# Kernel optimization log

Measured on AMD Instinct MI355X. Metric: run time of the kernel, lower is better.

The kernel has to match this reference:

```python
import jax, jax.numpy as jnp
from jax import lax

D_MODEL = 1024
BATCH = 8
SEQ = 2048
DEPTH = 1
DEC_BATCH = 128
DEC_SEQ = 4
PAST_LEN = 16384

N_META = 16
D_MIX = D_MODEL
D_TM = D_MIX // 2
TM_HEAD = 64
TM_HEADS = D_TM // TM_HEAD
DECAY_RANK = 64
AAA_RANK = 64
GATE_RANK = 128
D_TM_PROJ = 3 * D_TM + DECAY_RANK + AAA_RANK + GATE_RANK
D_LRU = D_MIX - D_TM
LRU_BLOCKS = 8
LRU_BLOCK = D_LRU // LRU_BLOCKS
LRU_CONV_W = 4
LRU_C = 8.0
D_IN_PROJ = D_TM_PROJ + 2 * D_LRU
D_FF = 3 * D_MODEL
FFN_CONV_W = 3
EPS = 1e-6
GN_EPS = 64e-5


def _rms(x, g):
    xf = x.astype(jnp.float32)
    y = xf * lax.rsqrt(jnp.mean(xf * xf, -1, keepdims=True) + EPS)
    return (y * g.astype(jnp.float32)).astype(x.dtype)


def _causal_dwconv(x, buf, w, b):
    width = w.shape[0]
    seq = x.shape[1]
    xc = jnp.concatenate([buf.astype(x.dtype), x], axis=1)
    y = b + xc[:, 0:seq] * w[0]
    for j in range(1, width):
        y = y + xc[:, j:j + seq] * w[j]
    return y.astype(x.dtype), xc[:, seq:]


def _rwkv7(u, shift_buf, s0, mu, w0, w_up, a0, a_up, g_up, k_k, k_a, r_k, gn_g, gn_b):
    f32 = jnp.float32
    bsz, seq = u.shape[0], u.shape[1]
    prev = jnp.concatenate([shift_buf[:, None].astype(u.dtype), u[:, :-1]], axis=1)
    um = (u + (prev - u) * mu).astype(f32)
    cuts = [D_TM, 2 * D_TM, 3 * D_TM, 3 * D_TM + DECAY_RANK, 3 * D_TM + DECAY_RANK + AAA_RANK]
    r, k, v, xw, xa, xg = jnp.split(um, cuts, axis=-1)
    w_log = -jax.nn.softplus(-(w0 + jnp.tanh(xw) @ w_up)) - 0.5
    decay = jnp.exp(-jnp.exp(w_log))
    a = jax.nn.sigmoid(a0 + xa @ a_up)
    g = jax.nn.sigmoid(xg) @ g_up
    kk = k * k_k
    k = k * (1.0 + (a - 1.0) * k_a)
    heads = lambda t: t.astype(f32).reshape(bsz, seq, TM_HEADS, TM_HEAD)
    rh, kh, vh, dh, ah, kkh = map(heads, (r, k, v, decay, a, kk))
    kkh = kkh * lax.rsqrt(jnp.maximum(jnp.sum(kkh * kkh, -1, keepdims=True), 1e-24))

    def step(s, inp):
        r_t, d_t, k_t, v_t, kk_t, a_t = inp
        s_kk = jnp.einsum('bhvk,bhk->bhv', s, kk_t)
        s = (s * d_t[:, :, None, :]
             - s_kk[..., None] * (kk_t * a_t)[:, :, None, :]
             + v_t[..., None] * k_t[:, :, None, :])
        return s, jnp.einsum('bhvk,bhk->bhv', s, r_t)

    xs = tuple(jnp.moveaxis(t, 1, 0) for t in (rh, dh, kh, vh, kkh, ah))
    s_new, ys = lax.scan(step, s0.astype(f32), xs)
    y = jnp.moveaxis(ys, 0, 1)
    mean = jnp.mean(y, -1, keepdims=True)
    var = jnp.mean(jnp.square(y - mean), -1, keepdims=True)
    y = ((y - mean) * lax.rsqrt(var + GN_EPS)).reshape(bsz, seq, D_TM) * gn_g + gn_b
    bonus = (jnp.sum(rh * kh * r_k, -1, keepdims=True) * vh).reshape(bsz, seq, D_TM)
    out = (y + bonus) * g
    return out.astype(u.dtype), u[:, -1], s_new


def _rglru(xb, gate, conv_buf, h0, pos, conv_w, conv_b, wa, ba, wx, bx, lam, out_g):
    f32 = jnp.float32
    bsz, seq = xb.shape[0], xb.shape[1]
    xc, new_buf = _causal_dwconv(xb, conv_buf, conv_w, conv_b)
    xcf = xc.astype(f32)
    blocks = xcf.reshape(bsz, seq, LRU_BLOCKS, LRU_BLOCK)
    r_g = jax.nn.sigmoid(jnp.einsum('blhi,hij->blhj', blocks, wa).reshape(bsz, seq, D_LRU) + ba)
    i_g = jax.nn.sigmoid(jnp.einsum('blhi,hij->blhj', blocks, wx).reshape(bsz, seq, D_LRU) + bx)
    log_a = -LRU_C * r_g * jax.nn.softplus(-lam.astype(f32))
    a = jnp.exp(log_a)
    mult = jnp.where((pos == 0)[None, :, None], 1.0, jnp.sqrt(-jnp.expm1(2.0 * log_a)))
    b = xcf * i_g * mult
    b = b.at[:, 0].add(a[:, 0] * h0.astype(f32))

    def comb(l, r):
        return (l[0] * r[0], r[0] * l[1] + r[1])

    _, h = lax.associative_scan(comb, (a, b), axis=1)
    y = _rms(h * jax.nn.gelu(gate.astype(f32)), out_g)
    return y.astype(xb.dtype), new_buf, h[:, -1]


def _layer(x, pos, tm_shift, tm_wkv, lru_conv, lru_h, ffn_conv, w):
    (norm1_g, w_in, tm_mu, tm_w0, tm_w_up, tm_a0, tm_a_up, tm_g_up, tm_k_k, tm_k_a, tm_r_k,
     tm_gn_g, tm_gn_b, lru_conv_w, lru_conv_b, lru_wa, lru_ba, lru_wx, lru_bx, lru_lambda,
     lru_out_g, w_out, norm2_g, ffn_w_up, ffn_w_gate, ffn_conv_w, ffn_conv_b, ffn_w_down) = w
    xn = _rms(x, norm1_g)
    u = jnp.einsum('bld,de->ble', xn, w_in)
    u_tm, u_lx, u_lg = jnp.split(u, [D_TM_PROJ, D_TM_PROJ + D_LRU], axis=-1)
    y_tm, new_shift, new_wkv = _rwkv7(u_tm, tm_shift, tm_wkv, tm_mu, tm_w0, tm_w_up, tm_a0, tm_a_up,
                                      tm_g_up, tm_k_k, tm_k_a, tm_r_k, tm_gn_g, tm_gn_b)
    y_lru, new_lconv, new_h = _rglru(u_lx, u_lg, lru_conv, lru_h, pos, lru_conv_w, lru_conv_b,
                                     lru_wa, lru_ba, lru_wx, lru_bx, lru_lambda, lru_out_g)
    x = x + jnp.einsum('ble,ed->bld', jnp.concatenate([y_tm, y_lru], axis=-1), w_out)
    xn = _rms(x, norm2_g)
    up = jnp.einsum('bld,df->blf', xn, ffn_w_up)
    upc, new_fconv = _causal_dwconv(up, ffn_conv, ffn_conv_w, ffn_conv_b)
    hid = jax.nn.gelu(upc) * jnp.einsum('bld,df->blf', xn, ffn_w_gate)
    x = x + jnp.einsum('blf,fd->bld', hid, ffn_w_down)
    return x, (new_shift, new_wkv, new_lconv, new_h, new_fconv)


def setup_inputs(seed: int = 0) -> dict:
    key = jax.random.key(seed)
    ks = iter(jax.random.split(key, 48))
    nrm = lambda shape, scale: scale * jax.random.normal(next(ks), shape, jnp.float32)
    uni = lambda shape, lo, hi: jax.random.uniform(next(ks), shape, jnp.float32, lo, hi)
    a_init = uni((DEPTH, D_LRU), 0.9, 0.999) ** (1.0 / LRU_C)
    lam = jnp.log(a_init) - jnp.log1p(-a_init)
    return {
        'x_prompt': nrm((BATCH, SEQ, D_MODEL), 1.0),
        'x_sample': nrm((DEC_BATCH, DEC_SEQ, D_MODEL), 1.0),
        'state_tm_shift': nrm((DEPTH, DEC_BATCH, D_TM_PROJ), 1.0),
        'state_tm_wkv': nrm((DEPTH, DEC_BATCH, TM_HEADS, TM_HEAD, TM_HEAD), 0.1),
        'state_lru_conv': nrm((DEPTH, DEC_BATCH, LRU_CONV_W - 1, D_LRU), 1.0),
        'state_lru_h': nrm((DEPTH, DEC_BATCH, D_LRU), 0.5),
        'state_ffn_conv': nrm((DEPTH, DEC_BATCH, FFN_CONV_W - 1, D_FF), 1.0),
        'meta_tokens': nrm((N_META, D_MODEL), 1.0),
        'norm1_g': 1.0 + nrm((DEPTH, D_MODEL), 0.01),
        'w_in': nrm((DEPTH, D_MODEL, D_IN_PROJ), D_MODEL ** -0.5),
        'tm_mu': uni((DEPTH, D_TM_PROJ), 0.0, 1.0),
        'tm_w0': uni((DEPTH, D_TM), -6.0, 1.0),
        'tm_w_up': nrm((DEPTH, DECAY_RANK, D_TM), 0.1),
        'tm_a0': nrm((DEPTH, D_TM), 0.1),
        'tm_a_up': nrm((DEPTH, AAA_RANK, D_TM), 0.1),
        'tm_g_up': nrm((DEPTH, GATE_RANK, D_TM), GATE_RANK ** -0.5),
        'tm_k_k': 0.85 + nrm((DEPTH, D_TM), 0.02),
        'tm_k_a': 1.0 + nrm((DEPTH, D_TM), 0.02),
        'tm_r_k': nrm((DEPTH, TM_HEADS, TM_HEAD), 0.1),
        'tm_gn_g': 1.0 + nrm((DEPTH, D_TM), 0.01),
        'tm_gn_b': nrm((DEPTH, D_TM), 0.01),
        'lru_conv_w': nrm((DEPTH, LRU_CONV_W, D_LRU), LRU_CONV_W ** -0.5),
        'lru_conv_b': nrm((DEPTH, D_LRU), 0.01),
        'lru_wa': nrm((DEPTH, LRU_BLOCKS, LRU_BLOCK, LRU_BLOCK), LRU_BLOCK ** -0.5),
        'lru_ba': nrm((DEPTH, D_LRU), 0.1),
        'lru_wx': nrm((DEPTH, LRU_BLOCKS, LRU_BLOCK, LRU_BLOCK), LRU_BLOCK ** -0.5),
        'lru_bx': nrm((DEPTH, D_LRU), 0.1),
        'lru_lambda': lam,
        'lru_out_g': 1.0 + nrm((DEPTH, D_LRU), 0.01),
        'w_out': nrm((DEPTH, D_MIX, D_MODEL), D_MIX ** -0.5),
        'norm2_g': 1.0 + nrm((DEPTH, D_MODEL), 0.01),
        'ffn_w_up': nrm((DEPTH, D_MODEL, D_FF), D_MODEL ** -0.5),
        'ffn_w_gate': nrm((DEPTH, D_MODEL, D_FF), D_MODEL ** -0.5),
        'ffn_conv_w': nrm((DEPTH, FFN_CONV_W, D_FF), FFN_CONV_W ** -0.5),
        'ffn_conv_b': nrm((DEPTH, D_FF), 0.01),
        'ffn_w_down': nrm((DEPTH, D_FF, D_MODEL), D_FF ** -0.5),
        'norm_f_g': 1.0 + nrm((D_MODEL,), 0.01),
    }


def reference(x_prompt, x_sample, state_tm_shift, state_tm_wkv, state_lru_conv, state_lru_h,
              state_ffn_conv, meta_tokens, norm1_g, w_in, tm_mu, tm_w0, tm_w_up, tm_a0, tm_a_up,
              tm_g_up, tm_k_k, tm_k_a, tm_r_k, tm_gn_g, tm_gn_b, lru_conv_w, lru_conv_b, lru_wa,
              lru_ba, lru_wx, lru_bx, lru_lambda, lru_out_g, w_out, norm2_g, ffn_w_up, ffn_w_gate,
              ffn_conv_w, ffn_conv_b, ffn_w_down, norm_f_g):
    f32 = jnp.float32
    bsz = x_prompt.shape[0]
    xp = jnp.concatenate(
        [jnp.broadcast_to(meta_tokens[None].astype(x_prompt.dtype), (bsz, N_META, D_MODEL)), x_prompt],
        axis=1)
    xs = x_sample
    pos_p = jnp.arange(xp.shape[1])
    pos_s = PAST_LEN + jnp.arange(xs.shape[1])
    z_shift = jnp.zeros((bsz, D_TM_PROJ), xp.dtype)
    z_wkv = jnp.zeros((bsz, TM_HEADS, TM_HEAD, TM_HEAD), f32)
    z_lconv = jnp.zeros((bsz, LRU_CONV_W - 1, D_LRU), xp.dtype)
    z_h = jnp.zeros((bsz, D_LRU), f32)
    z_fconv = jnp.zeros((bsz, FFN_CONV_W - 1, D_FF), xp.dtype)
    p_states = [[] for _ in range(5)]
    s_states = [[] for _ in range(5)]
    for l in range(DEPTH):
        w = (norm1_g[l], w_in[l], tm_mu[l], tm_w0[l], tm_w_up[l], tm_a0[l], tm_a_up[l], tm_g_up[l],
             tm_k_k[l], tm_k_a[l], tm_r_k[l], tm_gn_g[l], tm_gn_b[l], lru_conv_w[l], lru_conv_b[l],
             lru_wa[l], lru_ba[l], lru_wx[l], lru_bx[l], lru_lambda[l], lru_out_g[l], w_out[l],
             norm2_g[l], ffn_w_up[l], ffn_w_gate[l], ffn_conv_w[l], ffn_conv_b[l], ffn_w_down[l])
        xp, ps = _layer(xp, pos_p, z_shift, z_wkv, z_lconv, z_h, z_fconv, w)
        xs, ss = _layer(xs, pos_s, state_tm_shift[l], state_tm_wkv[l], state_lru_conv[l],
                        state_lru_h[l], state_ffn_conv[l], w)
        for i in range(5):
            p_states[i].append(ps[i])
            s_states[i].append(ss[i])
    y_prompt = _rms(xp, norm_f_g)[:, N_META:]
    y_sample = _rms(xs, norm_f_g)
    p_tm_shift, p_tm_wkv, p_lru_conv, p_lru_h, p_ffn_conv = [jnp.stack(s) for s in p_states]
    s_tm_shift, s_tm_wkv, s_lru_conv, s_lru_h, s_ffn_conv = [jnp.stack(s) for s in s_states]
    return (y_prompt, y_sample, p_tm_shift, p_tm_wkv, p_lru_conv, p_lru_h, p_ffn_conv,
            s_tm_shift, s_tm_wkv, s_lru_conv, s_lru_h, s_ffn_conv)
```

## Files before the change

kernel.hip:

```cpp
#include <hip/hip_runtime.h>
#include <hip/hip_cooperative_groups.h>
#include <cstdio>
#include <cstdint>
#include <cmath>
namespace pg8 {
#define PG8_LAS __attribute__((address_space(3)))
typedef unsigned short bf16_t;
typedef short bf16x8 __attribute__((ext_vector_type(8)));
typedef float f32x4 __attribute__((ext_vector_type(4)));
typedef unsigned u32x4 __attribute__((ext_vector_type(4)));
constexpr int BM = 256, BK = 64, HALF = 128, HTB = HALF * BK * 2  , STAGE_BYTES = 8 * HTB, NXCD = 8, WGM = 8;

__host__ __device__ __forceinline__ int lds_byte(int r, int c) { const int st = (r >> 4) * 2 + (c >> 5), rr = r & 15, cc = c & 31, ob = rr * 64 + cc * 2; return st * 1024 + (ob ^ (((ob >> 9) & 1) << 5)); }
__host__ __device__ __forceinline__ void stage_rc(int b, int& R, int& C) { const int st = b / 1024, sb = b % 1024, swz = sb ^ (((sb >> 9) & 1) << 5); R = (st >> 1) * 16 + swz / 64; C = (st & 1) * 32 + (swz % 64) / 2; }
__host__ __device__ __forceinline__ int perm32(int rho) { const int n = rho >> 4, i = rho & 15; return 8 * (i >> 2) + 4 * n + (i & 3); }

struct Unit { int pm, pn, ko, nt; };
struct Gemm { const bf16_t* A; const bf16_t* Bt; int M, N, K; };

struct StaticOrder {
    int nM, nN, nwg, G, c, ntk;
    __host__ __device__ void init(int M, int N, int G_, int c_, int K_) { nM = M / BM; nN = N / BM; nwg = nM * nN; G = G_; c = c_; ntk = K_ / BK; }
    __host__ __device__ bool next(int i, Unit& u) const {
        const long L = (long)i * G + c; if (L >= nwg) return false;
        int wgid = (int)L; { const int q = nwg / NXCD, r = nwg % NXCD, xcd = wgid % NXCD, off = wgid / NXCD; wgid = (xcd < r ? xcd * (q + 1) : r * (q + 1) + (xcd - r) * q) + off; }
        const int nig = WGM * nN, gid = wgid / nig, fm = gid * WGM, gsz = (nM - fm) < WGM ? (nM - fm) : WGM;
        u.pm = fm + ((wgid % nig) % gsz); u.pn = (wgid % nig) / gsz; u.ko = 0; u.nt = ntk; return true;
    }
    __device__ __forceinline__ void a_ready(const Unit&) const {}
    __device__ __forceinline__ void done(const Unit&) const {}
};

__device__ __forceinline__ unsigned cvt_pk_bf16(float lo, float hi) { unsigned r; asm volatile("v_cvt_pk_bf16_f32 %0, %1, %2" : "=v"(r) : "v"(lo), "v"(hi)); return r; }
typedef float f32x2 __attribute__((ext_vector_type(2)));
template <class Epi, class Sched, bool ALIGN_EPI = false, bool SP2 = false>
__device__ __forceinline__ void gemm_phase(PG8_LAS unsigned char* lds, const Gemm g, const Sched& S, const Epi& E) {
    const int tid = threadIdx.x, wid = __builtin_amdgcn_readfirstlane(tid >> 6), lane = tid & 63, wr = wid >> 2, wc = wid & 3, fr = lane & 15, fq = lane >> 4;
    const int K = g.K;
    unsigned voffA[2], voffB[2];
#pragma unroll
    for (int i = 0; i < 2; ++i) { int R, C; stage_rc(tid * 16 + i * 8192, R, C); const int Rb = Epi::PERM ? ((R & ~31) + perm32(R & 31)) : R;
        voffA[i] = (unsigned)(R * K + C) * 2u; voffB[i] = (unsigned)(Rb * K + C) * 2u; }
    const size_t kstep = (size_t)(BK * 2);
    const size_t hstep = (size_t)HALF * K * 2;
    const size_t tstep = 2 * hstep;
    const unsigned ldsw = (unsigned)wid * 1024u;
    const int aoff = lds_byte(wr * 64 + fr, fq * 8), boff = lds_byte(wc * 32 + fr, fq * 8);
#define PG8_SA(b, h) (((b) * 2 + (h)) * HTB)
#define PG8_SB(b, h) ((4 + (b) * 2 + (h)) * HTB)
#define PG8_STAGE(bufoff, gbase, voff) do { _Pragma("unroll") for (int _i = 0; _i < 2; ++_i) \
        __builtin_amdgcn_global_load_lds((const unsigned*)((const char*)(gbase) + (voff)[_i]), (PG8_LAS unsigned*)(lds + (bufoff) + ldsw + _i * 8192), 16, 0, 0); } while (0)
#define PG8_LDA(dst, b, h) do { _Pragma("unroll") for (int m = 0; m < 4; ++m) _Pragma("unroll") for (int k = 0; k < 2; ++k) dst[m][k] = *(const PG8_LAS bf16x8*)(lds + PG8_SA(b, h) + aoff + m * 2048 + k * 1024); } while (0)
// ... 133 lines not shown
static_assert(WS_SSQ2 + (size_t)MP * 16 * 4 <= WS_WUP, "ssq");
static_assert(WS_HID + (size_t)M_MAIN * DFF * 2 <= 256 * MiB, "hid");
static_assert(WS_U + (size_t)MP * DIN * 2 <= WS_XN, "u");
static_assert(WS_WIN + (size_t)DIN * D * 2 <= WS_LRU, "win");
static_assert(WS_AP + (size_t)MP * 256 * 2 <= WS_XC && WS_XC + (size_t)MP * 512 * 2 <= WS_BA, "ap/xc");
static_assert(WS_GB + (size_t)MP * 1024 * 2 <= 256 * MiB, "gb");
static_assert(WS_REC + (size_t)R_END * 4096 <= WS_LRU && WS_LRU + (size_t)R_END * 2048 <= WS_BA, "rec/lru");
static_assert(WS_Y + (size_t)R_END * 2048 <= 256 * MiB, "y");
constexpr size_t DO_GA = 0, DO_LTOT = (size_t)MP * 1536 * 2, DO_CARRY = DO_LTOT + 513 * 2 * 512 * 4, DO_BON = DO_CARRY + 8 * 64 * 512 * 4, DO_WOUT = O_SFC * 4;
static_assert(DO_BON + (size_t)R_END * 8 * 4 <= O_PSHIFT * 4, "d_out scratch");

struct Args { const float* in[N_IN]; float* out; unsigned char* ws; int ph_lo, ph_hi; };

__device__ __forceinline__ float bf2f(bf16 h) { return __uint_as_float(((unsigned)h) << 16); }
__device__ __forceinline__ unsigned f2bf(float f) { unsigned u = __float_as_uint(f); return (u + 0x7fffu + ((u >> 16) & 1u)) >> 16; }
__device__ __forceinline__ unsigned pk2(float lo, float hi) { return f2bf(lo) | (f2bf(hi) << 16); }
__device__ __forceinline__ float lo16(unsigned w) { return __uint_as_float(w << 16); }
__device__ __forceinline__ float hi16(unsigned w) { return __uint_as_float(w & 0xffff0000u); }
__device__ __forceinline__ float sigm(float x) { return 1.f / (1.f + __expf(-x)); }
__device__ __forceinline__ float softplus_(float z) { return fmaxf(z, 0.f) + log1pf(__expf(-fabsf(z))); }
__device__ __forceinline__ float gelu_tanh(float x) { const float u = 1.5957691216057308f * (x + 0.044715f * x * x * x); return x / (1.f + __expf(-u)); }
__device__ __forceinline__ float tanh_(float x) { const float e = __expf(2.f * x); return 1.f - 2.f / (e + 1.f); }
__device__ __forceinline__ float wave_sum(float v) {
#pragma unroll
    for (int o = 1; o < 64; o <<= 1) v += __shfl_xor(v, o);
    return v;
}
template <int CTRL> __device__ __forceinline__ float dpp_f(float x) { return __int_as_float(__builtin_amdgcn_update_dpp(0, __float_as_int(x), CTRL, 0xF, 0xF, true)); }
__device__ __forceinline__ float allsum16(float x) { x += dpp_f<0xB1>(x); x += dpp_f<0x4E>(x); x += dpp_f<0x141>(x); x += dpp_f<0x140>(x); return x; }

struct RowInfo { int kind, b, t; };
__device__ __forceinline__ RowInfo row_info(int row) {
    RowInfo r;
    if (row < R_SAMPLE) { r.kind = 0; r.b = row >> 11; r.t = (row & 2047) + NMETA; }
    else if (row < R_META) { r.kind = 1; r.b = (row - R_SAMPLE) >> 2; r.t = (row - R_SAMPLE) & 3; }
    else if (row < R_END) { r.kind = 2; r.b = 0; r.t = row - R_META; }
    else { r.kind = 3; r.b = 0; r.t = 0; }
    return r;
}
__device__ __forceinline__ int prompt_row(int b, int t) { return t < NMETA ? R_META + t : b * SEQ + t - NMETA; }
__device__ __forceinline__ int row_back(const RowInfo& ri, int row, int j) {
    const int tt = ri.t - j; if (tt < 0) return -1;
    if (ri.kind == 1) return row - j;
    return prompt_row(ri.b, tt);
}
__device__ __forceinline__ void unpack8(const u32x4 w, float (&f)[8]) {
    f[0] = lo16(w.x); f[1] = hi16(w.x); f[2] = lo16(w.y); f[3] = hi16(w.y); f[4] = lo16(w.z); f[5] = hi16(w.z); f[6] = lo16(w.w); f[7] = hi16(w.w);
}
__device__ __forceinline__ float row_rs(const float* ssq, int row) {
    const f32x4* p = (const f32x4*)(ssq + (size_t)row * 16); const f32x4 a = p[0], b = p[1], c = p[2], d = p[3];
    const float s = ((a.x + a.y) + (a.z + a.w)) + ((b.x + b.y) + (b.z + b.w)) + ((c.x + c.y) + (c.z + c.w)) + ((d.x + d.y) + (d.z + d.w));
    return rsqrtf(s * (1.f / 1024.f) + EPS);
}

#define EPI_ROW(ai, m) (u.pm * 256 + (ai) * 128 + wr * 64 + (m) * 16 + fr)
#define EPI_COL(bj) (u.pn * 256 + (bj) * 128 + wc * 32 + 8 * fq)
struct EpiX1 {
    static constexpr bool PERM = true, AFTER_DRAIN = false;
    const float* xp; const float* xs; const float* meta; float* x1; bf16* x1b; float* ssq;
    __device__ __forceinline__ void operator()(const f32x4 (&acc)[2][2][4][2], const pg8::Unit& u, int wr, int wc, int fr, int fq) const {
#pragma unroll
        for (int ai = 0; ai < 2; ++ai)
#pragma unroll
            for (int m = 0; m < 4; ++m) {
                const int row = EPI_ROW(ai, m);
                const float* res = row < R_SAMPLE ? xp + (size_t)row * D : row < R_META ? xs + (size_t)(row - R_SAMPLE) * D : row < R_END ? meta + (size_t)(row - R_META) * D : nullptr;
                float s = 0.f;
#pragma unroll
                for (int bj = 0; bj < 2; ++bj) {
                    const int col = EPI_COL(bj);
                    f32x4 v0 = acc[ai][bj][m][0], v1 = acc[ai][bj][m][1];
                    if (res) { v0 += *(const f32x4*)(res + col); v1 += *(const f32x4*)(res + col + 4); }
                    if (row < M_MAIN) { *(f32x4*)(x1 + (size_t)row * D + col) = v0; *(f32x4*)(x1 + (size_t)row * D + col + 4) = v1; }
                    u32x4 w; w.x = pk2(v0.x, v0.y); w.y = pk2(v0.z, v0.w); w.z = pk2(v1.x, v1.y); w.w = pk2(v1.z, v1.w);
                    *(u32x4*)(x1b + (size_t)row * D + col) = w;
                    s += (v0.x * v0.x + v0.y * v0.y) + (v0.z * v0.z + v0.w * v0.w) + (v1.x * v1.x + v1.y * v1.y) + (v1.z * v1.z + v1.w * v1.w);
                }
                s += __shfl_xor(s, 16); s += __shfl_xor(s, 32);
                if (fq == 0) ssq[(size_t)row * 16 + u.pn * 4 + wc] = s;
            }
    }
};
struct EpiUp {
    static constexpr bool PERM = true, AFTER_DRAIN = false;
    const float* ssq; bf16* up; float* pffn; float* sffn;
    __device__ __forceinline__ void operator()(const f32x4 (&acc)[2][2][4][2], const pg8::Unit& u, int wr, int wc, int fr, int fq) const {
#pragma unroll
        for (int ai = 0; ai < 2; ++ai)
#pragma unroll
            for (int m = 0; m < 4; ++m) {
                const int row = EPI_ROW(ai, m);
                const float rs = row_rs(ssq, row);
                const RowInfo ri = row_info(row);
                float* st = nullptr;
                if (ri.kind == 0 && ri.t >= TP - 2) st = pffn + ((size_t)ri.b * 2 + (ri.t - (TP - 2))) * DFF;
                else if (ri.kind == 1 && ri.t >= 2) st = sffn + ((size_t)ri.b * 2 + (ri.t - 2)) * DFF;
#pragma unroll
                for (int bj = 0; bj < 2; ++bj) {
                    const int col = EPI_COL(bj);
                    const f32x4 v0 = acc[ai][bj][m][0] * rs, v1 = acc[ai][bj][m][1] * rs;
// ... 166 lines not shown
}

__device__ __forceinline__ void p0_transpose_item(const float* W, int K, int N, bf16* WT, const float* ksc, LAS float* scr, int item, int lane) {
    const int nblk = N / 32, kb = item / nblk, nb = item % nblk, k0 = 64 * kb, n0 = 32 * nb;
#pragma unroll
    for (int i = 0; i < 32; ++i) { const int kk = 2 * i + (lane >> 5); float v = W[(size_t)(k0 + kk) * N + n0 + (lane & 31)]; if (ksc) v *= ksc[k0 + kk]; scr[kk * 33 + (lane & 31)] = v; }
    asm volatile("s_waitcnt lgkmcnt(0)" ::: "memory");
    const int c = lane & 7;
#pragma unroll
    for (int j = 0; j < 4; ++j) { const int n = (lane >> 3) + 8 * j; const LAS float* s = scr + (8 * c) * 33 + n;
        u32x4 o; o.x = pk2(s[0 * 33], s[1 * 33]); o.y = pk2(s[2 * 33], s[3 * 33]); o.z = pk2(s[4 * 33], s[5 * 33]); o.w = pk2(s[6 * 33], s[7 * 33]);
        *(u32x4*)(WT + (size_t)(n0 + n) * K + k0 + 8 * c) = o; }
    asm volatile("s_waitcnt lgkmcnt(0)" ::: "memory");
}
__device__ __forceinline__ void phase_p0(const Args& A, LAS unsigned char* lds, int G) {
    const int tid = threadIdx.x, lane = tid & 63, wave = tid >> 6;
    LAS float* scr = (LAS float*)(lds + wave * 16384);
    const int gw = blockIdx.x * 8 + wave, NGW = G * 8;
    unsigned char* ws = A.ws;
    constexpr int I_IN = 16 * 88, I_OUT = 16 * 32, I_UPI = 16 * 96, I_DN = 48 * 32, NIT = I_IN + I_OUT + 2 * I_UPI + I_DN;
    for (int it = gw; it < NIT; it += NGW) {
        int r = it;
        if (r < I_IN) { p0_transpose_item(A.in[I_WIN], D, DIN, (bf16*)(ws + WS_WIN), nullptr, scr, r, lane); continue; } r -= I_IN;
        if (r < I_OUT) { p0_transpose_item(A.in[I_WOUT], D, D, (bf16*)((unsigned char*)A.out + DO_WOUT), nullptr, scr, r, lane); continue; } r -= I_OUT;
        if (r < I_UPI) { p0_transpose_item(A.in[I_FUP], D, DFF, (bf16*)(ws + WS_WUP), A.in[I_N2G], scr, r, lane); continue; } r -= I_UPI;
        if (r < I_UPI) { p0_transpose_item(A.in[I_FGATE], D, DFF, (bf16*)(ws + WS_WGATE), A.in[I_N2G], scr, r, lane); continue; } r -= I_UPI;
        p0_transpose_item(A.in[I_FDOWN], DFF, D, (bf16*)(ws + WS_WDOWN), nullptr, scr, r, lane);
    }
    const int gt = blockIdx.x * 512 + tid, NGT = G * 512;
    { bf16* BA = (bf16*)(ws + WS_BA); const float* wup = A.in[I_WUP]; const float* aup = A.in[I_AUP]; const float* gup = A.in[I_GUP];
      for (int e = gt; e < 1536 * 256; e += NGT) { const int n = e >> 8, k = e & 255; float v = 0.f;
// ... 4 lines not shown
    { bf16* BB = (bf16*)(ws + WS_BB); const float* wa = A.in[I_LWA]; const float* wx = A.in[I_LWX];
      for (int e = gt; e < 1024 * 512; e += NGT) { const int n = e >> 9, k = e & 511, nn = n & 511, h = nn >> 6, j = nn & 63; float v = 0.f;
          if ((k >> 6) == h) { const float* Wm = n < 512 ? wa : wx; v = Wm[(h * 64 + (k & 63)) * 64 + j]; }
          BB[e] = (bf16)f2bf(v); } }
    bf16* XN = (bf16*)(ws + WS_XN); const float* g1 = A.in[I_N1G];
    for (int row = gw; row < MP; row += NGW) {
        const float* src = row < R_SAMPLE ? A.in[I_XP] + (size_t)row * D : row < R_META ? A.in[I_XS] + (size_t)(row - R_SAMPLE) * D : row < R_END ? A.in[I_META] + (size_t)(row - R_META) * D : nullptr;
        u32x2* o = (u32x2*)(XN + (size_t)row * D);
        if (!src) {
#pragma unroll
            for (int j = 0; j < 4; ++j) o[lane + 64 * j] = (u32x2){0u, 0u};
            continue; }
        f32x4 v[4]; float s = 0.f;
#pragma unroll
        for (int j = 0; j < 4; ++j) { v[j] = ((const f32x4*)src)[lane + 64 * j]; s += (v[j].x * v[j].x + v[j].y * v[j].y) + (v[j].z * v[j].z + v[j].w * v[j].w); }
        const float rs = rsqrtf(wave_sum(s) * (1.f / D) + EPS);
#pragma unroll
        for (int j = 0; j < 4; ++j) { const f32x4 g = ((const f32x4*)g1)[lane + 64 * j];
            o[lane + 64 * j] = (u32x2){pk2(v[j].x * rs * g.x, v[j].y * rs * g.y), pk2(v[j].z * rs * g.z, v[j].w * rs * g.w)}; }
    }
}

__device__ __forceinline__ void phase_e1(const Args& A, int G) {
    const int tid = threadIdx.x, lane = tid & 63, wave = tid >> 6;
    const int gw = blockIdx.x * 8 + wave, NGW = G * 8;
    unsigned char* ws = A.ws;
    const bf16* U = (const bf16*)(ws + WS_U); bf16* AP = (bf16*)(ws + WS_AP); bf16* XC = (bf16*)(ws + WS_XC);
    const float* mu = A.in[I_MU]; const float* sts = A.in[I_STS]; const float* slc = A.in[I_SLC]; const float* lcw = A.in[I_LCW]; const float* lcb = A.in[I_LCB];
    for (int row = gw; row < MP; row += NGW) {
        bf16* ap = AP + (size_t)row * 256; bf16* xc = XC + (size_t)row * 512;
        const RowInfo ri = row_info(row);
        if (ri.kind == 3) { ((u32x2*)ap)[lane] = (u32x2){0u, 0u}; ((u32x4*)xc)[lane] = (u32x4){0u, 0u, 0u, 0u}; continue; }
        const bf16* urow = U + (size_t)row * DIN;
        const int r1 = row_back(ri, row, 1);
        {
            const int c0 = 1536 + 4 * lane;
            const u32x2 uw = *(const u32x2*)(urow + c0);
            float u[4] = {lo16(uw.x), hi16(uw.x), lo16(uw.y), hi16(uw.y)}, p[4];
            if (r1 >= 0) { const u32x2 pw = *(const u32x2*)(U + (size_t)r1 * DIN + c0); p[0] = lo16(pw.x); p[1] = hi16(pw.x); p[2] = lo16(pw.y); p[3] = hi16(pw.y); }
// ... 29 lines not shown
            u32x4 w; w.x = pk2(acc[0], acc[1]); w.y = pk2(acc[2], acc[3]); w.z = pk2(acc[4], acc[5]); w.w = pk2(acc[6], acc[7]);
            ((u32x4*)xc)[lane] = w;
            float* lco = nullptr;
            if (ri.kind == 0 && ri.t >= TP - 3) lco = A.out + O_PLC + ((size_t)ri.b * 3 + (ri.t - (TP - 3))) * 512 + c;
            else if (ri.kind == 1 && ri.t >= 1) lco = A.out + O_SLC + ((size_t)ri.b * 3 + (ri.t - 1)) * 512 + c;
            if (lco) { *(f32x4*)lco = (f32x4){cur[0], cur[1], cur[2], cur[3]}; *(f32x4*)(lco + 4) = (f32x4){cur[4], cur[5], cur[6], cur[7]}; }
        }
        float* sho = nullptr;
        if (ri.kind == 0 && ri.t == TP - 1) sho = A.out + O_PSHIFT + (size_t)ri.b * DTMP;
        else if (ri.kind == 1 && ri.t == DS - 1) sho = A.out + O_SSHIFT + (size_t)ri.b * DTMP;
        if (sho) for (int i = lane; i < DTMP; i += 64) sho[i] = bf2f(urow[i]);
    }
}

__device__ __forceinline__ float sum8(float x) { x += dpp_f<0xB1>(x); x += dpp_f<0x4E>(x); x += dpp_f<0x141>(x); return x; }
__device__ __forceinline__ void ld8f(const float* p, float (&f)[8]) { const f32x4 a = *(const f32x4*)p, b = *(const f32x4*)(p + 4); f[0] = a.x; f[1] = a.y; f[2] = a.z; f[3] = a.w; f[4] = b.x; f[5] = b.y; f[6] = b.z; f[7] = b.w; }
__device__ __forceinline__ u32x4 pack8(const float (&o)[8]) { u32x4 w; w.x = pk2(o[0], o[1]); w.y = pk2(o[2], o[3]); w.z = pk2(o[4], o[5]); w.w = pk2(o[6], o[7]); return w; }
__device__ __forceinline__ void phase_e2(const Args& A, int G) {
    const int tid = threadIdx.x, lane = tid & 63, wave = tid >> 6;
    unsigned char* ws = A.ws;
    const bf16* U = (const bf16*)(ws + WS_U); const bf16* GB = (const bf16*)(ws + WS_GB); const bf16* GA = (const bf16*)((unsigned char*)A.out + DO_GA);
    bf16* REC = (bf16*)(ws + WS_REC); bf16* LRU = (bf16*)(ws + WS_LRU);
    float* LTOT = (float*)((unsigned char*)A.out + DO_LTOT); float* BON = (float*)((unsigned char*)A.out + DO_BON);
    const float* mu = A.in[I_MU]; const float* sts = A.in[I_STS]; const float* slc = A.in[I_SLC]; const float* slh = A.in[I_SLH];
    for (int unit = blockIdx.x; unit < 513 + DB; unit += G) {
        int row0, ntok, kind;
        if (unit < 512) { row0 = unit * 32; ntok = 32; kind = 0; } else if (unit == 512) { row0 = R_META; ntok = 16; kind = 2; } else { row0 = R_SAMPLE + (unit - 513) * 4; ntok = 4; kind = 1; }
        const int c = tid;
        const float sp = softplus_(-A.in[I_LAM][c]);
        const float cw0 = A.in[I_LCW][c], cw1 = A.in[I_LCW][512 + c], cw2 = A.in[I_LCW][1024 + c], cw3 = A.in[I_LCW][1536 + c], cbias = A.in[I_LCB][c];
        const float ba_ = A.in[I_LBA][c], bx_ = A.in[I_LBX][c];
        float l1 = 0.f, l2 = 0.f, l3 = 0.f, H = 0.f, P = 1.f;
        if (kind == 0) { const RowInfo ri0 = row_info(row0);
            l1 = bf2f(U[(size_t)row_back(ri0, row0, 1) * DIN + DTMP + c]); l2 = bf2f(U[(size_t)row_back(ri0, row0, 2) * DIN + DTMP + c]); l3 = bf2f(U[(size_t)row_back(ri0, row0, 3) * DIN + DTMP + c]); }
        else if (kind == 1) { const int b = unit - 513; l3 = slc[((size_t)b * 3 + 0) * 512 + c]; l2 = slc[((size_t)b * 3 + 1) * 512 + c]; l1 = slc[((size_t)b * 3 + 2) * 512 + c]; H = slh[(size_t)b * 512 + c]; }
#pragma unroll 4
        for (int j = 0; j < ntok; ++j) {
            const int row = row0 + j;
            const float l0 = bf2f(U[(size_t)row * DIN + DTMP + c]);
            const float xc = cbias + cw0 * l3 + cw1 * l2 + cw2 * l1 + cw3 * l0;
            l3 = l2; l2 = l1; l1 = l0;
            const float ra = bf2f(GB[(size_t)row * 1024 + c]) + ba_, ix = bf2f(GB[(size_t)row * 1024 + 512 + c]) + bx_;
            const float rg = sigm(ra), ig = sigm(ix);
            const float la = -8.f * rg * sp, a = __expf(la);
            float mult = sqrtf(fmaxf(1.f - __expf(2.f * la), 0.f)); if (kind == 2 && j == 0) mult = 1.f;
            H = a * H + xc * ig * mult; P = P * a;
            LRU[(size_t)row * 1024 + c] = (bf16)f2bf(H); LRU[(size_t)row * 1024 + 512 + c] = (bf16)f2bf(kind == 1 ? 0.f : P);
        }
        if (kind == 1) A.out[O_SLH + (size_t)(unit - 513) * 512 + c] = H;
        else { LTOT[((size_t)unit * 2 + 0) * 512 + c] = P; LTOT[((size_t)unit * 2 + 1) * 512 + c] = H; }
    }
    {
        const int c = 8 * lane, h = lane >> 3, gw = blockIdx.x * 8 + wave, NGW = G * 8;
        float mr[8], mk[8], w0[8], a0[8], kkw[8], kaw[8], rkw[8];
        ld8f(mu + c, mr); ld8f(mu + 512 + c, mk); ld8f(A.in[I_W0] + c, w0); ld8f(A.in[I_A0] + c, a0); ld8f(A.in[I_KK] + c, kkw); ld8f(A.in[I_KA] + c, kaw); ld8f(A.in[I_RK] + c, rkw);
        for (int row = gw; row < R_END; row += NGW) {
            const RowInfo ri = row_info(row); const int r1 = row_back(ri, row, 1);
            const bf16* ur = U + (size_t)row * DIN;
            float u_r[8], u_k[8], p_r[8], p_k[8], wp[8], ap[8];
            unpack8(*(const u32x4*)(ur + c), u_r); unpack8(*(const u32x4*)(ur + 512 + c), u_k);
            unpack8(*(const u32x4*)(GA + (size_t)row * 1536 + c), wp); unpack8(*(const u32x4*)(GA + (size_t)row * 1536 + 512 + c), ap);
            if (r1 >= 0) { unpack8(*(const u32x4*)(U + (size_t)r1 * DIN + c), p_r); unpack8(*(const u32x4*)(U + (size_t)r1 * DIN + 512 + c), p_k); }
            else if (ri.kind == 1) { ld8f(sts + (size_t)ri.b * DTMP + c, p_r); ld8f(sts + (size_t)ri.b * DTMP + 512 + c, p_k); }
            else {
#pragma unroll
                for (int i = 0; i < 8; ++i) { p_r[i] = 0.f; p_k[i] = 0.f; } }
            float av[8], xv[8], kk[8], kp[8], ss = 0.f, bs = 0.f;
#pragma unroll
            for (int i = 0; i < 8; ++i) {
                const float um_r = u_r[i] + (p_r[i] - u_r[i]) * mr[i], um_k = u_k[i] + (p_k[i] - u_k[i]) * mk[i];
                const float z = -(wp[i] + w0[i]);
                const float w_log = -(fmaxf(z, 0.f) + __logf(1.f + __expf(-fabsf(z)))) - 0.5f;
                const float e = __expf(w_log); xv[i] = 1.f - __expf(-e);
                av[i] = sigm(ap[i] + a0[i]);
                kk[i] = um_k * kkw[i]; ss += kk[i] * kk[i];
                kp[i] = um_k * (1.f + (av[i] - 1.f) * kaw[i]);
                bs += um_r * kp[i] * rkw[i];
            }
            ss = sum8(ss); bs = sum8(bs);
            const float rn = rsqrtf(fmaxf(ss, 1e-24f));
#pragma unroll
            for (int i = 0; i < 8; ++i) kk[i] *= rn;
            bf16* rec = REC + ((size_t)row * 8 + h) * 256 + (lane & 7) * 8;
            *(u32x4*)rec = pack8(av); *(u32x4*)(rec + 64) = pack8(xv); *(u32x4*)(rec + 128) = pack8(kk); *(u32x4*)(rec + 192) = pack8(kp);
            if ((lane & 7) == 0) BON[(size_t)row * 8 + h] = bs;
        }
    }
}

struct Raw { bf16 a, x, kk, kp, ur, uv, pr, pv; };
__device__ __forceinline__ void m2_load(Raw (&raw)[8], const bf16* REC, const bf16* U, int b, int h, int t0, int ns, int k, int sub) {
#pragma unroll
    for (int i = 0; i < 8; ++i) {
        const int s = sub + 4 * i;
        raw[i].a = 0; raw[i].x = 0; raw[i].kk = 0; raw[i].kp = 0; raw[i].ur = 0; raw[i].uv = 0; raw[i].pr = 0; raw[i].pv = 0;
// ... 25 lines not shown
    o.kp = *(const LAS f32x4*)(p + 192 + 4 * ks); o.r = *(const LAS f32x4*)(p + 256 + 4 * ks); o.v = p[320 + vrow];
}
__device__ __forceinline__ float dot4(const f32x4 a, const f32x4 b) { f32x2 t = a.xy * b.xy; t = a.zw * b.zw + t; return t.x + t.y; }
__device__ __forceinline__ void scan_step2(f32x4& S, const StepOps& o, float& yp) {
    float d = dot4(S, o.kk);
    d += dpp_f<0xB1>(d); yp += dpp_f<0xB1>(yp); d += dpp_f<0x4E>(d); yp += dpp_f<0x4E>(yp);
    d += dpp_f<0x141>(d); yp += dpp_f<0x141>(yp); d += dpp_f<0x140>(d); yp += dpp_f<0x140>(yp);
    S = S * o.dd + d * o.nka + o.v * o.kp;
}
__device__ __forceinline__ float scan_step(f32x4& S, const StepOps& o) {
    float d = dot4(S, o.kk); d = allsum16(d);
    S = S * o.dd + d * o.nka + o.v * o.kp;
    float y = dot4(S, o.r); return allsum16(y);
}
__device__ __forceinline__ void phase_m2(const Args& A, LAS unsigned char* lds, int G) {
    const int tid = threadIdx.x, lane = tid & 63, wave = tid >> 6;
    unsigned char* ws = A.ws;
    const bf16* U = (const bf16*)(ws + WS_U); const bf16* REC = (const bf16*)(ws + WS_REC); float* Y = (float*)(ws + WS_Y);
    const float* LTOT = (const float*)((unsigned char*)A.out + DO_LTOT); float* CARRY = (float*)((unsigned char*)A.out + DO_CARRY);
    const float* mu = A.in[I_MU];
    for (int b = blockIdx.x; b < NB; b += G) {
        const int c = tid; float carry = LTOT[((size_t)512 * 2 + 1) * 512 + c];
        float Pv[64], Hv[64];
#pragma unroll
        for (int i = 0; i < 64; ++i) { const int un = b * 64 + i; Pv[i] = LTOT[((size_t)un * 2 + 0) * 512 + c]; Hv[i] = LTOT[((size_t)un * 2 + 1) * 512 + c]; }
#pragma unroll
        for (int i = 0; i < 64; ++i) { CARRY[((size_t)b * 64 + i) * 512 + c] = carry; carry = Pv[i] * carry + Hv[i]; }
        A.out[O_PLH + (size_t)b * 512 + c] = carry;
    }
    const int ks = lane & 15, rl = lane >> 4;
    for (int item = blockIdx.x; item < 256; item += G) {
// ... 48 lines not shown
            const u32x2 wr_ = *(const u32x2*)(U + (size_t)row * DIN + h * 64 + 4 * ks);
            const f32x4 ur4 = (f32x4){lo16(wr_.x), hi16(wr_.x), lo16(wr_.y), hi16(wr_.y)};
            const float uv = bf2f(U[(size_t)row * DIN + 1024 + h * 64 + v]);
            f32x4 pr4; float pv;
            if (t > 0) { const u32x2 w = *(const u32x2*)(U + (size_t)(row - 1) * DIN + h * 64 + 4 * ks); pr4 = (f32x4){lo16(w.x), hi16(w.x), lo16(w.y), hi16(w.y)}; pv = bf2f(U[(size_t)(row - 1) * DIN + 1024 + h * 64 + v]); }
            else { pr4 = *(const f32x4*)(sts + (size_t)b * DTMP + h * 64 + 4 * ks); pv = sts[(size_t)b * DTMP + 1024 + h * 64 + v]; }
            o[t].r = ur4 + (pr4 - ur4) * mr4; o[t].v = uv + (pv - uv) * mv; o[t].nka = -(o[t].kk * a4);
        }
#pragma unroll
        for (int t = 0; t < DS; ++t) { const float y = scan_step(S, o[t]); if (ks == 0) Y[(size_t)(R_SAMPLE + 4 * b + t) * 512 + h * 64 + v] = y; }
        *(f32x4*)(A.out + O_SWKV + ((size_t)bh * 64 + v) * 64 + 4 * ks) = S;
    }
}

__device__ __forceinline__ void phase_m3(const Args& A, int G) {
    const int tid = threadIdx.x, lane = tid & 63, wave = tid >> 6;
    const int gw = blockIdx.x * 8 + wave, NGW = G * 8;
    unsigned char* ws = A.ws;
    const bf16* U = (const bf16*)(ws + WS_U); const bf16* GA = (const bf16*)((unsigned char*)A.out + DO_GA); const bf16* LRU = (const bf16*)(ws + WS_LRU);
    const float* Y = (const float*)(ws + WS_Y); const float* CARRY = (const float*)((unsigned char*)A.out + DO_CARRY); const float* BON = (const float*)((unsigned char*)A.out + DO_BON);
    bf16* MIX = (bf16*)(ws + WS_MIX);
    const float* sts = A.in[I_STS];
    const int c = 8 * lane, h = lane >> 3;
    float mv[8], gg[8], gb[8], og[8];
    ld8f(A.in[I_MU] + 1024 + c, mv); ld8f(A.in[I_GNG] + c, gg); ld8f(A.in[I_GNB] + c, gb); ld8f(A.in[I_LOG] + c, og);
    for (int row = gw; row < MP; row += NGW) {
        bf16* mo = MIX + (size_t)row * D;
        const RowInfo ri = row_info(row);
        if (ri.kind == 3) { ((u32x4*)mo)[lane] = (u32x4){0u, 0u, 0u, 0u}; ((u32x4*)mo)[64 + lane] = (u32x4){0u, 0u, 0u, 0u}; continue; }
        const int r1 = row_back(ri, row, 1);
        float y[8], uv[8], pv[8], g[8], hv[8], pp[8], gt[8], cr[8];
// ... 7 lines not shown
        else if (ri.kind == 1) ld8f(sts + (size_t)ri.b * DTMP + 1024 + c, pv);
        else {
#pragma unroll
            for (int i = 0; i < 8; ++i) pv[i] = 0.f; }
        if (ri.kind == 0) ld8f(CARRY + ((size_t)ri.b * 64 + ((row & 2047) >> 5)) * 512 + c, cr);
        else {
#pragma unroll
            for (int i = 0; i < 8; ++i) cr[i] = 0.f; }
        float s = 0.f;
#pragma unroll
        for (int i = 0; i < 8; ++i) s += y[i];
        const float mean = sum8(s) * (1.f / 64.f);
        float q = 0.f;
#pragma unroll
        for (int i = 0; i < 8; ++i) { y[i] -= mean; q += y[i] * y[i]; }
        const float rstd = rsqrtf(sum8(q) * (1.f / 64.f) + GN_EPS);
        float o[8];
#pragma unroll
        for (int i = 0; i < 8; ++i) { const float vv = uv[i] + (pv[i] - uv[i]) * mv[i]; o[i] = (y[i] * rstd * gg[i] + gb[i] + bon * vv) * g[i]; }
        *(u32x4*)(mo + c) = pack8(o);
        float z[8], s2 = 0.f;
#pragma unroll
        for (int i = 0; i < 8; ++i) { z[i] = (hv[i] + pp[i] * cr[i]) * gelu_tanh(gt[i]); s2 += z[i] * z[i]; }
        const float rs = rsqrtf(wave_sum(s2) * (1.f / 512.f) + EPS);
#pragma unroll
        for (int i = 0; i < 8; ++i) o[i] = z[i] * rs * og[i];
        *(u32x4*)(mo + 512 + c) = pack8(o);
    }
}

__device__ __forceinline__ void phase_final(const Args& A, int G) {
    const int tid = threadIdx.x, lane = tid & 63, wave = tid >> 6;
    const int gw = blockIdx.x * 8 + wave, NGW = G * 8;
    const float* gf = A.in[I_NFG];
    f32x4 g[4];
#pragma unroll
    for (int j = 0; j < 4; ++j) g[j] = ((const f32x4*)gf)[lane + 64 * j];
    for (int row = gw; row < M_MAIN; row += NGW) {
        f32x4* p = (f32x4*)(A.out + (size_t)row * D);
        f32x4 v[4]; float s = 0.f;
#pragma unroll
        for (int j = 0; j < 4; ++j) { v[j] = p[lane + 64 * j]; s += (v[j].x * v[j].x + v[j].y * v[j].y) + (v[j].z * v[j].z + v[j].w * v[j].w); }
        const float rs = rsqrtf(wave_sum(s) * (1.f / D) + EPS);
#pragma unroll
        for (int j = 0; j < 4; ++j) p[lane + 64 * j] = v[j] * rs * g[j];
    }
}

namespace cg = cooperative_groups;
__global__ void __launch_bounds__(512, 2) mk_fwd(Args args) {
    extern __shared__ __attribute__((aligned(16))) unsigned char lds_raw[];
    LAS unsigned char* lds = (LAS unsigned char*)lds_raw;
    const int G = gridDim.x, tid = threadIdx.x;
    volatile LAS unsigned* MISC = (volatile LAS unsigned*)(lds + 131072 + 320);
    if (tid < 64) ((LAS unsigned*)(lds + 131072))[tid + 64] = 0u, ((LAS unsigned*)(lds + 131072))[tid] = 0u;
    __syncthreads();
    const int lo = args.ph_lo, hi = args.ph_hi;
    XcdBarrier bar; bar.bar = (unsigned*)(args.ws + WS_CTL) + 4096; bar.x = 0; bar.st = nullptr;
// ... 61 lines not shown
```

Baseline: 1.317 ms.

## Use raw AMDGCN math intrinsics, hardware bf16 convert, and restrict epilogue pointers

Swaps expf, rsqrtf, sqrtf and division for raw amdgcn exp2, rcp, rsq and sqrt intrinsics in the activation and normalization helpers. Packs bf16 through a vector convert, which can lower to the hardware pack instruction, in place of manual integer rounding. Marks the GEMM epilogue pointers __restrict__ and hides threadIdx behind an empty asm. The aim is fewer ALU instructions in elementwise phases and epilogues, at the cost of slightly less accurate transcendentals and possibly different NaN and rounding handling.

```diff
diff --git a/kernel.hip b/kernel.hip
--- a/kernel.hip
+++ b/kernel.hip
@@ -3,6 +3,7 @@
 #include <cstdio>
 #include <cstdint>
 #include <cmath>
+__device__ __forceinline__ int my_tid() { int t = threadIdx.x; asm volatile("" : "+v"(t)); return t; }
 namespace pg8 {
 #define PG8_LAS __attribute__((address_space(3)))
 typedef unsigned short bf16_t;
@@ -35,7 +36,7 @@
 typedef float f32x2 __attribute__((ext_vector_type(2)));
 template <class Epi, class Sched, bool ALIGN_EPI = false, bool SP2 = false>
 __device__ __forceinline__ void gemm_phase(PG8_LAS unsigned char* lds, const Gemm g, const Sched& S, const Epi& E) {
-    const int tid = threadIdx.x, wid = __builtin_amdgcn_readfirstlane(tid >> 6), lane = tid & 63, wr = wid >> 2, wc = wid & 3, fr = lane & 15, fq = lane >> 4;
+    const int tid = my_tid(), wid = __builtin_amdgcn_readfirstlane(tid >> 6), lane = tid & 63, wr = wid >> 2, wc = wid & 3, fr = lane & 15, fq = lane >> 4;
     const int K = g.K;
     unsigned voffA[2], voffB[2];
 #pragma unroll
@@ -199,13 +200,14 @@
 
 __device__ __forceinline__ float bf2f(bf16 h) { return __uint_as_float(((unsigned)h) << 16); }
 __device__ __forceinline__ unsigned f2bf(float f) { unsigned u = __float_as_uint(f); return (u + 0x7fffu + ((u >> 16) & 1u)) >> 16; }
-__device__ __forceinline__ unsigned pk2(float lo, float hi) { return f2bf(lo) | (f2bf(hi) << 16); }
+typedef float f32x2_t __attribute__((ext_vector_type(2))); typedef __bf16 bf16x2_t __attribute__((ext_vector_type(2)));
+__device__ __forceinline__ unsigned pk2(float lo, float hi) { const f32x2_t v = {lo, hi}; const bf16x2_t b = __builtin_convertvector(v, bf16x2_t); return __builtin_bit_cast(unsigned, b); }
 __device__ __forceinline__ float lo16(unsigned w) { return __uint_as_float(w << 16); }
 __device__ __forceinline__ float hi16(unsigned w) { return __uint_as_float(w & 0xffff0000u); }
-__device__ __forceinline__ float sigm(float x) { return 1.f / (1.f + __expf(-x)); }
+__device__ __forceinline__ float sigm(float x) { return __builtin_amdgcn_rcpf(1.f + __builtin_amdgcn_exp2f(-1.4426950409f * x)); }
 __device__ __forceinline__ float softplus_(float z) { return fmaxf(z, 0.f) + log1pf(__expf(-fabsf(z))); }
-__device__ __forceinline__ float gelu_tanh(float x) { const float u = 1.5957691216057308f * (x + 0.044715f * x * x * x); return x / (1.f + __expf(-u)); }
-__device__ __forceinline__ float tanh_(float x) { const float e = __expf(2.f * x); return 1.f - 2.f / (e + 1.f); }
+__device__ __forceinline__ float gelu_tanh(float x) { const float t = x * (-2.3022082f + -0.10294324f * (x * x)); return x * __builtin_amdgcn_rcpf(1.f + __builtin_amdgcn_exp2f(t)); }
+__device__ __forceinline__ float tanh_(float x) { const float e = __builtin_amdgcn_exp2f(2.8853900818f * x); return 1.f - 2.f * __builtin_amdgcn_rcpf(e + 1.f); }
 __device__ __forceinline__ float wave_sum(float v) {
 #pragma unroll
     for (int o = 1; o < 64; o <<= 1) v += __shfl_xor(v, o);
@@ -232,17 +234,19 @@
 __device__ __forceinline__ void unpack8(const u32x4 w, float (&f)[8]) {
     f[0] = lo16(w.x); f[1] = hi16(w.x); f[2] = lo16(w.y); f[3] = hi16(w.y); f[4] = lo16(w.z); f[5] = hi16(w.z); f[6] = lo16(w.w); f[7] = hi16(w.w);
 }
+__device__ __forceinline__ void ld8f(const float* p, float (&f)[8]) { const f32x4 a = *(const f32x4*)p, b = *(const f32x4*)(p + 4); f[0] = a.x; f[1] = a.y; f[2] = a.z; f[3] = a.w; f[4] = b.x; f[5] = b.y; f[6] = b.z; f[7] = b.w; }
+__device__ __forceinline__ u32x4 pack8(const float (&o)[8]) { u32x4 w; w.x = pk2(o[0], o[1]); w.y = pk2(o[2], o[3]); w.z = pk2(o[4], o[5]); w.w = pk2(o[6], o[7]); return w; }
 __device__ __forceinline__ float row_rs(const float* ssq, int row) {
     const f32x4* p = (const f32x4*)(ssq + (size_t)row * 16); const f32x4 a = p[0], b = p[1], c = p[2], d = p[3];
     const float s = ((a.x + a.y) + (a.z + a.w)) + ((b.x + b.y) + (b.z + b.w)) + ((c.x + c.y) + (c.z + c.w)) + ((d.x + d.y) + (d.z + d.w));
-    return rsqrtf(s * (1.f / 1024.f) + EPS);
+    return __builtin_amdgcn_rsqf(s * (1.f / 1024.f) + EPS);
 }
 
 #define EPI_ROW(ai, m) (u.pm * 256 + (ai) * 128 + wr * 64 + (m) * 16 + fr)
 #define EPI_COL(bj) (u.pn * 256 + (bj) * 128 + wc * 32 + 8 * fq)
 struct EpiX1 {
     static constexpr bool PERM = true, AFTER_DRAIN = false;
-    const float* xp; const float* xs; const float* meta; float* x1; bf16* x1b; float* ssq;
+    const float* __restrict__ xp; const float* __restrict__ xs; const float* __restrict__ meta; float* __restrict__ x1; bf16* __restrict__ x1b; float* __restrict__ ssq;
     __device__ __forceinline__ void operator()(const f32x4 (&acc)[2][2][4][2], const pg8::Unit& u, int wr, int wc, int fr, int fq) const {
 #pragma unroll
         for (int ai = 0; ai < 2; ++ai)
@@ -268,7 +272,7 @@
 };
 struct EpiUp {
     static constexpr bool PERM = true, AFTER_DRAIN = false;
-    const float* ssq; bf16* up; float* pffn; float* sffn;
+    const float* __restrict__ ssq; bf16* __restrict__ up; float* __restrict__ pffn; float* __restrict__ sffn;
     __device__ __forceinline__ void operator()(const f32x4 (&acc)[2][2][4][2], const pg8::Unit& u, int wr, int wc, int fr, int fq) const {
 #pragma unroll
         for (int ai = 0; ai < 2; ++ai)
@@ -465,7 +469,7 @@
     asm volatile("s_waitcnt lgkmcnt(0)" ::: "memory");
 }
 __device__ __forceinline__ void phase_p0(const Args& A, LAS unsigned char* lds, int G) {
-    const int tid = threadIdx.x, lane = tid & 63, wave = tid >> 6;
+    const int tid = my_tid(), lane = tid & 63, wave = tid >> 6;
     LAS float* scr = (LAS float*)(lds + wave * 16384);
     const int gw = blockIdx.x * 8 + wave, NGW = G * 8;
     unsigned char* ws = A.ws;
@@ -500,7 +504,7 @@
         f32x4 v[4]; float s = 0.f;
 #pragma unroll
         for (int j = 0; j < 4; ++j) { v[j] = ((const f32x4*)src)[lane + 64 * j]; s += (v[j].x * v[j].x + v[j].y * v[j].y) + (v[j].z * v[j].z + v[j].w * v[j].w); }
-        const float rs = rsqrtf(wave_sum(s) * (1.f / D) + EPS);
+        const float rs = __builtin_amdgcn_rsqf(wave_sum(s) * (1.f / D) + EPS);
 #pragma unroll
         for (int j = 0; j < 4; ++j) { const f32x4 g = ((const f32x4*)g1)[lane + 64 * j];
             o[lane + 64 * j] = (u32x2){pk2(v[j].x * rs * g.x, v[j].y * rs * g.y), pk2(v[j].z * rs * g.z, v[j].w * rs * g.w)}; }
@@ -508,7 +512,7 @@
 }
 
 __device__ __forceinline__ void phase_e1(const Args& A, int G) {
-    const int tid = threadIdx.x, lane = tid & 63, wave = tid >> 6;
+    const int tid = my_tid(), lane = tid & 63, wave = tid >> 6;
     const int gw = blockIdx.x * 8 + wave, NGW = G * 8;
     unsigned char* ws = A.ws;
     const bf16* U = (const bf16*)(ws + WS_U); bf16* AP = (bf16*)(ws + WS_AP); bf16* XC = (bf16*)(ws + WS_XC);
@@ -568,10 +572,8 @@
 }
 
 __device__ __forceinline__ float sum8(float x) { x += dpp_f<0xB1>(x); x += dpp_f<0x4E>(x); x += dpp_f<0x141>(x); return x; }
-__device__ __forceinline__ void ld8f(const float* p, float (&f)[8]) { const f32x4 a = *(const f32x4*)p, b = *(const f32x4*)(p + 4); f[0] = a.x; f[1] = a.y; f[2] = a.z; f[3] = a.w; f[4] = b.x; f[5] = b.y; f[6] = b.z; f[7] = b.w; }
-__device__ __forceinline__ u32x4 pack8(const float (&o)[8]) { u32x4 w; w.x = pk2(o[0], o[1]); w.y = pk2(o[2], o[3]); w.z = pk2(o[4], o[5]); w.w = pk2(o[6], o[7]); return w; }
 __device__ __forceinline__ void phase_e2(const Args& A, int G) {
-    const int tid = threadIdx.x, lane = tid & 63, wave = tid >> 6;
+    const int tid = my_tid(), lane = tid & 63, wave = tid >> 6;
     unsigned char* ws = A.ws;
     const bf16* U = (const bf16*)(ws + WS_U); const bf16* GB = (const bf16*)(ws + WS_GB); const bf16* GA = (const bf16*)((unsigned char*)A.out + DO_GA);
     bf16* REC = (bf16*)(ws + WS_REC); bf16* LRU = (bf16*)(ws + WS_LRU);
@@ -596,8 +598,8 @@
             l3 = l2; l2 = l1; l1 = l0;
             const float ra = bf2f(GB[(size_t)row * 1024 + c]) + ba_, ix = bf2f(GB[(size_t)row * 1024 + 512 + c]) + bx_;
             const float rg = sigm(ra), ig = sigm(ix);
-            const float la = -8.f * rg * sp, a = __expf(la);
-            float mult = sqrtf(fmaxf(1.f - __expf(2.f * la), 0.f)); if (kind == 2 && j == 0) mult = 1.f;
+            const float la = -8.f * rg * sp, a = __builtin_amdgcn_exp2f(1.4426950409f * la);
+            float mult = __builtin_amdgcn_sqrtf(fmaxf(1.f - __builtin_amdgcn_exp2f(2.8853900818f * la), 0.f)); if (kind == 2 && j == 0) mult = 1.f;
             H = a * H + xc * ig * mult; P = P * a;
             LRU[(size_t)row * 1024 + c] = (bf16)f2bf(H); LRU[(size_t)row * 1024 + 512 + c] = (bf16)f2bf(kind == 1 ? 0.f : P);
         }
@@ -625,14 +627,14 @@
                 const float um_r = u_r[i] + (p_r[i] - u_r[i]) * mr[i], um_k = u_k[i] + (p_k[i] - u_k[i]) * mk[i];
                 const float z = -(wp[i] + w0[i]);
                 const float w_log = -(fmaxf(z, 0.f) + __logf(1.f + __expf(-fabsf(z)))) - 0.5f;
-                const float e = __expf(w_log); xv[i] = 1.f - __expf(-e);
+                const float e = __builtin_amdgcn_exp2f(1.4426950409f * w_log); xv[i] = 1.f - __builtin_amdgcn_exp2f(-1.4426950409f * e);
                 av[i] = sigm(ap[i] + a0[i]);
                 kk[i] = um_k * kkw[i]; ss += kk[i] * kk[i];
                 kp[i] = um_k * (1.f + (av[i] - 1.f) * kaw[i]);
                 bs += um_r * kp[i] * rkw[i];
             }
             ss = sum8(ss); bs = sum8(bs);
-            const float rn = rsqrtf(fmaxf(ss, 1e-24f));
+            const float rn = __builtin_amdgcn_rsqf(fmaxf(ss, 1e-24f));
 #pragma unroll
             for (int i = 0; i < 8; ++i) kk[i] *= rn;
             bf16* rec = REC + ((size_t)row * 8 + h) * 256 + (lane & 7) * 8;
@@ -688,7 +690,7 @@
     float y = dot4(S, o.r); return allsum16(y);
 }
 __device__ __forceinline__ void phase_m2(const Args& A, LAS unsigned char* lds, int G) {
-    const int tid = threadIdx.x, lane = tid & 63, wave = tid >> 6;
+    const int tid = my_tid(), lane = tid & 63, wave = tid >> 6;
     unsigned char* ws = A.ws;
     const bf16* U = (const bf16*)(ws + WS_U); const bf16* REC = (const bf16*)(ws + WS_REC); float* Y = (float*)(ws + WS_Y);
     const float* LTOT = (const float*)((unsigned char*)A.out + DO_LTOT); float* CARRY = (float*)((unsigned char*)A.out + DO_CARRY);
@@ -767,7 +769,7 @@
 }
 
 __device__ __forceinline__ void phase_m3(const Args& A, int G) {
-    const int tid = threadIdx.x, lane = tid & 63, wave = tid >> 6;
+    const int tid = my_tid(), lane = tid & 63, wave = tid >> 6;
     const int gw = blockIdx.x * 8 + wave, NGW = G * 8;
     unsigned char* ws = A.ws;
     const bf16* U = (const bf16*)(ws + WS_U); const bf16* GA = (const bf16*)((unsigned char*)A.out + DO_GA); const bf16* LRU = (const bf16*)(ws + WS_LRU);
@@ -805,7 +807,7 @@
         float q = 0.f;
 #pragma unroll
         for (int i = 0; i < 8; ++i) { y[i] -= mean; q += y[i] * y[i]; }
-        const float rstd = rsqrtf(sum8(q) * (1.f / 64.f) + GN_EPS);
+        const float rstd = __builtin_amdgcn_rsqf(sum8(q) * (1.f / 64.f) + GN_EPS);
         float o[8];
 #pragma unroll
         for (int i = 0; i < 8; ++i) { const float vv = uv[i] + (pv[i] - uv[i]) * mv[i]; o[i] = (y[i] * rstd * gg[i] + gb[i] + bon * vv) * g[i]; }
@@ -813,7 +815,7 @@
         float z[8], s2 = 0.f;
 #pragma unroll
         for (int i = 0; i < 8; ++i) { z[i] = (hv[i] + pp[i] * cr[i]) * gelu_tanh(gt[i]); s2 += z[i] * z[i]; }
-        const float rs = rsqrtf(wave_sum(s2) * (1.f / 512.f) + EPS);
+        const float rs = __builtin_amdgcn_rsqf(wave_sum(s2) * (1.f / 512.f) + EPS);
 #pragma unroll
         for (int i = 0; i < 8; ++i) o[i] = z[i] * rs * og[i];
         *(u32x4*)(mo + 512 + c) = pack8(o);
@@ -821,7 +823,7 @@
 }
 
 __device__ __forceinline__ void phase_final(const Args& A, int G) {
-    const int tid = threadIdx.x, lane = tid & 63, wave = tid >> 6;
+    const int tid = my_tid(), lane = tid & 63, wave = tid >> 6;
     const int gw = blockIdx.x * 8 + wave, NGW = G * 8;
     const float* gf = A.in[I_NFG];
     f32x4 g[4];
@@ -832,7 +834,7 @@
         f32x4 v[4]; float s = 0.f;
 #pragma unroll
         for (int j = 0; j < 4; ++j) { v[j] = p[lane + 64 * j]; s += (v[j].x * v[j].x + v[j].y * v[j].y) + (v[j].z * v[j].z + v[j].w * v[j].w); }
-        const float rs = rsqrtf(wave_sum(s) * (1.f / D) + EPS);
+        const float rs = __builtin_amdgcn_rsqf(wave_sum(s) * (1.f / D) + EPS);
 #pragma unroll
         for (int j = 0; j < 4; ++j) p[lane + 64 * j] = v[j] * rs * g[j];
     }
```

After: 1.270 ms. 1.04x faster.
